# Performance work log

Measured on AMD Instinct MI355X. Metric: run time of the kernel, lower is better.

## Reference

```python
import math
import jax, jax.numpy as jnp
from jax import lax
import numpy as np

D_MODEL = 1024
BATCH = 8
SEQ = 4096
DEPTH = 2

HEAD_DIM = 64
N_HEADS = 4
MIX_WIDTH = N_HEADS * HEAD_DIM
N_MIXERS = 4
ROPE_THETA = 500000.0
ROPE_FRACTION_DEN = 4
Q_BLOCK = 128
SPARSE_Q_BLOCK = 32
DIFF_DIM = HEAD_DIM // 2
MOBA_BLOCK = 256
MOBA_TOPK = 3
NSA_CMP_LEN = 32
NSA_CMP_STRIDE = 16
NSA_SLC_BLOCK = 64
NSA_TOPN = 16
NSA_WINDOW = 512
NSA_KV_DIM = HEAD_DIM
FFN_HIDDEN = -(-8 * D_MODEL // (3 * 256)) * 256
NEG_INF = -1e30
BIG = 1e30
RMS_EPS = 1e-6
IN_SPLITS = (MIX_WIDTH,) * 10 + (NSA_KV_DIM,) * 6 + (3 * N_HEADS,)
IN_COLS = sum(IN_SPLITS)


def _rms_norm(x, g):
    xf = x.astype(jnp.float32)
    y = xf * lax.rsqrt(jnp.mean(xf * xf, axis=-1, keepdims=True) + RMS_EPS)
    return (y * g.astype(jnp.float32)).astype(x.dtype)


def _rope(x, pos):
    d = x.shape[-1]
    r = d // ROPE_FRACTION_DEN
    half = r // 2
    inv = ROPE_THETA ** (-jnp.arange(half, dtype=jnp.float32) * 2.0 / r)
    ang = pos.astype(jnp.float32)[:, None] * inv[None, :]
    cos, sin = jnp.cos(ang), jnp.sin(ang)
    xf = x.astype(jnp.float32)
    x1, x2 = xf[..., :half], xf[..., half:r]
    out = jnp.concatenate([x1 * cos - x2 * sin, x2 * cos + x1 * sin, xf[..., r:]], axis=-1)
    return out.astype(x.dtype)


def _heads(t):
    b, s, _ = t.shape
    return t.reshape(b, s, N_HEADS, -1).transpose(0, 2, 1, 3)


def _merge_heads(o):
    b, h, s, d = o.shape
    return o.transpose(0, 2, 1, 3).reshape(b, s, h * d)


def _masked_softmax(s, mask):
    s = jnp.where(mask, s.astype(jnp.float32), NEG_INF)
    m = jnp.max(s, axis=-1, keepdims=True)
    e = jnp.where(mask, jnp.exp(s - m), 0.0)
    return e / jnp.maximum(jnp.sum(e, axis=-1, keepdims=True), 1e-30)


def _sweep(fn, seq, blk):
    return lax.map(fn, jnp.arange(seq // blk, dtype=jnp.int32) * blk)


def _unblock(y):
    n, b, h, c, d = y.shape
    return jnp.transpose(y, (1, 2, 0, 3, 4)).reshape(b, h, n * c, d)


def _stick_breaking(q, k, v):
    b, h, s, d = q.shape
    scale = 1.0 / math.sqrt(d)
    kpos = jnp.arange(s, dtype=jnp.int32)

    def blk(c0):
        qb = lax.dynamic_slice_in_dim(q, c0, Q_BLOCK, axis=2)
        z = jnp.einsum('bhqd,bhkd->bhqk', qb, k).astype(jnp.float32) * scale
        qpos = c0 + jnp.arange(Q_BLOCK, dtype=jnp.int32)
        mask = kpos[None, :] < qpos[:, None]
        log1m = jnp.where(mask, jax.nn.log_sigmoid(-z), 0.0)
        between = lax.cumsum(log1m, axis=3, reverse=True) - log1m
        a = jnp.where(mask, jnp.exp(jax.nn.log_sigmoid(z) + between), 0.0)
        return jnp.einsum('bhqk,bhkd->bhqd', a.astype(v.dtype), v)

    return _unblock(_sweep(blk, s, Q_BLOCK))


def _diff_attention(q1, q2, k1, k2, v, lam):
    b, h, s, d = q1.shape
    scale = 1.0 / math.sqrt(d)
    kpos = jnp.arange(s, dtype=jnp.int32)

    def blk(c0):
        qpos = c0 + jnp.arange(Q_BLOCK, dtype=jnp.int32)
        mask = kpos[None, :] <= qpos[:, None]
        q1b = lax.dynamic_slice_in_dim(q1, c0, Q_BLOCK, axis=2)
        q2b = lax.dynamic_slice_in_dim(q2, c0, Q_BLOCK, axis=2)
        p1 = _masked_softmax(jnp.einsum('bhqd,bhkd->bhqk', q1b, k1).astype(jnp.float32) * scale, mask)
        p2 = _masked_softmax(jnp.einsum('bhqd,bhkd->bhqk', q2b, k2).astype(jnp.float32) * scale, mask)
        p = p1 - lam * p2
        return jnp.einsum('bhqk,bhkd->bhqd', p.astype(v.dtype), v)

    return _unblock(_sweep(blk, s, Q_BLOCK))


def _moba(q, k, v):
    b, h, s, d = q.shape
    scale = 1.0 / math.sqrt(d)
    nb = -(-s // MOBA_BLOCK)
    pad = nb * MOBA_BLOCK - s
    kb = jnp.pad(k, ((0, 0), (0, 0), (0, pad), (0, 0))).reshape(b, h, nb, MOBA_BLOCK, d)
    vb = jnp.pad(v, ((0, 0), (0, 0), (0, pad), (0, 0))).reshape(b, h, nb, MOBA_BLOCK, d)
    kmean = jnp.mean(kb.astype(jnp.float32), axis=3).astype(k.dtype)
    ksel = min(MOBA_TOPK, nb - 1)
    bi = jnp.arange(b)[:, None, None, None]
    hi = jnp.arange(h)[None, :, None, None]
    blk_ids = jnp.arange(nb, dtype=jnp.int32)
    off = jnp.arange(MOBA_BLOCK, dtype=jnp.int32)
    L = MOBA_BLOCK
    C = SPARSE_Q_BLOCK

    def blk(c0):
        qb = lax.dynamic_slice_in_dim(q, c0, C, axis=2)
        qpos = c0 + jnp.arange(C, dtype=jnp.int32)
        ob = c0 // MOBA_BLOCK
        k_own = lax.dynamic_index_in_dim(kb, ob, axis=2, keepdims=False)
        v_own = lax.dynamic_index_in_dim(vb, ob, axis=2, keepdims=False)
        s_own = jnp.einsum('bhqd,bhkd->bhqk', qb, k_own).astype(jnp.float32) * scale
        m_own = jnp.broadcast_to((ob * MOBA_BLOCK + off)[None, :] <= qpos[:, None], s_own.shape)
        if ksel == 0:
            p_own = _masked_softmax(s_own, m_own).astype(v.dtype)
            return jnp.einsum('bhqk,bhkd->bhqd', p_own, v_own)
        gate = jnp.einsum('bhqd,bhnd->bhqn', qb, kmean).astype(jnp.float32)
        gate = jnp.where(blk_ids < ob, gate, NEG_INF)
        _, idx = lax.top_k(gate, ksel)
        valid = idx < ob
        k_sel = kb[bi, hi, idx]
        v_sel = vb[bi, hi, idx]
        s_sel = jnp.einsum('bhqd,bhqnkd->bhqnk', qb, k_sel).astype(jnp.float32) * scale
        m_sel = jnp.broadcast_to(valid[..., None], s_sel.shape)
        sc = jnp.concatenate([s_sel.reshape(b, h, C, ksel * L), s_own], axis=-1)
        mk = jnp.concatenate([m_sel.reshape(b, h, C, ksel * L), m_own], axis=-1)
        p = _masked_softmax(sc, mk).astype(v.dtype)
        p_sel = p[..., :ksel * L].reshape(b, h, C, ksel, L)
        p_own = p[..., ksel * L:]
        return (jnp.einsum('bhqnk,bhqnkd->bhqd', p_sel, v_sel)
                + jnp.einsum('bhqk,bhkd->bhqd', p_own, v_own))

    return _unblock(_sweep(blk, s, C))


def _nsa(q, kc_tok, vc_tok, ks, vs, kw, vw, gates, kn_g, cmp_pe, cmp_w):
    b, h, s, d = q.shape
    scale = 1.0 / math.sqrt(d)
    pos = jnp.arange(s, dtype=jnp.int32)
    C = SPARSE_Q_BLOCK
    nc = (s - NSA_CMP_LEN) // NSA_CMP_STRIDE + 1
    cstart = NSA_CMP_STRIDE * jnp.arange(nc, dtype=jnp.int32)
    widx = cstart[:, None] + jnp.arange(NSA_CMP_LEN, dtype=jnp.int32)[None, :]
    cmp_end = cstart + (NSA_CMP_LEN - 1)

    def compress(t, pe, w):
        blocks = t[:, widx] + pe
        return blocks.reshape(b, nc, NSA_CMP_LEN * d) @ w

    kc = _rope(_rms_norm(compress(kc_tok, cmp_pe[0], cmp_w[0]), kn_g[0]), cmp_end)
    vc = compress(vc_tok, cmp_pe[1], cmp_w[1])
    ns = s // NSA_SLC_BLOCK
    ntop = min(NSA_TOPN, ns)
    ks = _rope(_rms_norm(ks, kn_g[1]), pos)
    ksb = ks.reshape(b, ns, NSA_SLC_BLOCK, d)
    vsb = vs.reshape(b, ns, NSA_SLC_BLOCK, d)
    sstart = NSA_SLC_BLOCK * jnp.arange(ns, dtype=jnp.int32)
    overlap = jnp.clip(jnp.minimum(cstart[:, None] + NSA_CMP_LEN, sstart[None, :] + NSA_SLC_BLOCK)
                       - jnp.maximum(cstart[:, None], sstart[None, :]), 0, None)
    cmp_to_slc = overlap.astype(jnp.float32) / NSA_CMP_STRIDE
    slc_ids = jnp.arange(ns, dtype=jnp.int32)
    slc_off = jnp.arange(NSA_SLC_BLOCK, dtype=jnp.int32)
    bi = jnp.arange(b)[:, None, None]
    kw = _rope(_rms_norm(kw, kn_g[2]), pos)
    kw_pad = jnp.pad(kw, ((0, 0), (NSA_WINDOW, 0), (0, 0)))
    vw_pad = jnp.pad(vw, ((0, 0), (NSA_WINDOW, 0), (0, 0)))
    woff = jnp.arange(NSA_WINDOW + C, dtype=jnp.int32)

    def blk(c0):
        qb = lax.dynamic_slice_in_dim(q, c0, C, axis=2)
        qpos = c0 + jnp.arange(C, dtype=jnp.int32)
        s_c = jnp.einsum('bhqd,bnd->bhqn', qb, kc).astype(jnp.float32) * scale
        p_c = _masked_softmax(s_c, cmp_end[None, :] <= qpos[:, None])
        o_c = jnp.einsum('bhqn,bnd->bhqd', p_c.astype(vc.dtype), vc)
        imp = jnp.einsum('bhqn,nj->bqj', p_c, cmp_to_slc)
        cur = qpos // NSA_SLC_BLOCK
        forced = ((slc_ids[None, :] == 0) | (slc_ids[None, :] == cur[:, None])
                  | (slc_ids[None, :] == cur[:, None] - 1))
        allowed = slc_ids[None, :] <= cur[:, None]
        score = jnp.where(allowed, jnp.where(forced, BIG, imp), NEG_INF)
        _, idx = lax.top_k(score, ntop)
        k_sel = ksb[bi, idx]
        v_sel = vsb[bi, idx]
        kpos_sel = idx[..., None] * NSA_SLC_BLOCK + slc_off
        m_s = (kpos_sel <= qpos[None, :, None, None]).reshape(b, 1, C, ntop * NSA_SLC_BLOCK)
        s_s = jnp.einsum('bhqd,bqnkd->bhqnk', qb, k_sel).astype(jnp.float32) * scale
        p_s = _masked_softmax(s_s.reshape(b, h, C, ntop * NSA_SLC_BLOCK), m_s)
        p_s = p_s.reshape(b, h, C, ntop, NSA_SLC_BLOCK).astype(v_sel.dtype)
        o_s = jnp.einsum('bhqnk,bqnkd->bhqd', p_s, v_sel)
        kwb = lax.dynamic_slice_in_dim(kw_pad, c0, NSA_WINDOW + C, axis=1)
        vwb = lax.dynamic_slice_in_dim(vw_pad, c0, NSA_WINDOW + C, axis=1)
        kp = c0 - NSA_WINDOW + woff
        m_w = ((kp[None, :] <= qpos[:, None]) & (kp[None, :] > qpos[:, None] - NSA_WINDOW)
               & (kp[None, :] >= 0))
        s_w = jnp.einsum('bhqd,bkd->bhqk', qb, kwb).astype(jnp.float32) * scale
        o_w = jnp.einsum('bhqk,bkd->bhqd', _masked_softmax(s_w, m_w).astype(vwb.dtype), vwb)
        return (o_c, o_s, o_w)

    o_c, o_s, o_w = _sweep(blk, s, C)
    return gates[0] * _unblock(o_c) + gates[1] * _unblock(o_s) + gates[2] * _unblock(o_w)


def setup_inputs(seed: int = 0) -> dict:
    key = jax.random.key(seed)
    ks = jax.random.split(key, 21)
    D, L = D_MODEL, DEPTH

    def nrm(k, shape, scale):
        return jax.random.normal(k, shape, jnp.float32) * scale

    def gain(k, shape):
        return 1.0 + nrm(k, shape, 0.05)

    return {
        "x": nrm(ks[0], (BATCH, SEQ, D), 1.0),
        "attn_norm_g": gain(ks[1], (L, D)),
        "w_in": nrm(ks[2], (L, D, IN_COLS), D ** -0.5),
        "diff_qn_g": gain(ks[3], (L, DIFF_DIM)),
        "diff_kn_g": gain(ks[4], (L, DIFF_DIM)),
        "diff_lam": nrm(ks[5], (L, 4, DIFF_DIM), 0.1),
        "diff_subln_g": gain(ks[6], (L, HEAD_DIM)),
        "moba_qn_g": gain(ks[7], (L, HEAD_DIM)),
        "moba_kn_g": gain(ks[8], (L, HEAD_DIM)),
        "nsa_qn_g": gain(ks[9], (L, HEAD_DIM)),
        "nsa_kn_g": gain(ks[10], (L, 3, NSA_KV_DIM)),
# ... rest of the reference not shown
```

## Files before the change

kernel.hip:

```cpp
#include <hip/hip_runtime.h>
#include <hip/hip_cooperative_groups.h>
#include <cstdio>
#include <cstdint>
namespace cg = cooperative_groups;
#define PG8_LAS __attribute__((address_space(3)))
#define LAS __attribute__((address_space(3)))
#define DI __device__ __forceinline__
#ifndef GEMM_SEL
#define GEMM_SEL 0xffu
#endif
#ifndef LB2
#define LB2
#endif
#ifndef PH_MASK
#define PH_MASK 0xffffffffu
#endif
__device__ __forceinline__ int fresh_lane() { int l; asm volatile("v_mbcnt_lo_u32_b32 %0, -1, 0\n\tv_mbcnt_hi_u32_b32 %0, -1, %0" : "=v"(l)); return l; }
#ifndef DIFF_MERGED
#define DIFF_MERGED 0
#endif
#ifndef PIPE64
#define PIPE64 1
#endif
namespace pg8 {
// ... 472 lines not shown
#pragma unroll
                for (int e = 0; e < 8; ++e) { float c, s; rope_cs(pos, inv[e], c, s); v[e] = (sub == 0) ? (v[e] * c - pr[e] * s) : (v[e] * c + pr[e] * s); }
            }
        }
#pragma unroll
        for (int e = 0; e < 8; ++e) kacc[e] += v[e];
        u32x4 w; w.x = cvtpk(v[0] * qs, v[1] * qs); w.y = cvtpk(v[2] * qs, v[3] * qs); w.z = cvtpk(v[4] * qs, v[5] * qs); w.w = cvtpk(v[6] * qs, v[7] * qs);
        p0[(size_t)i * 8 * NIN / 8] = w;
    }
    if (km) {
#pragma unroll
        for (int e = 0; e < 8; ++e) { float a = kacc[e]; a += shx(a, 8, lane); a += shx(a, 16, lane); a += shx32(a, lane); kacc[e] = a; }
        if (tl == 0) { float* kmp = (float*)(P.ws + WS_KMEAN) + ((((size_t)((blk >> 6) * 4 + (sp - 12)) * 16 + ((blk >> 2) & 15)) * 4 + (blk & 3)) * 64) + 8 * sub;
            *(f32x4*)kmp = (f32x4){kacc[0], kacc[1], kacc[2], kacc[3]}; *(f32x4*)(kmp + 4) = (f32x4){kacc[4], kacc[5], kacc[6], kacc[7]}; }
    }
}
#define MFMA32(a, b, c) __builtin_amdgcn_mfma_f32_32x32x16_bf16((a), (b), (c), 0, 0, 0)
DI void prep_compress_item(const Params& P, int l, int it, LAS unsigned char* lds, int wave, int lane) {
    const bf16_t* hb = (const bf16_t*)(P.ws + WS_H);
    const int kv = it & 1, nt = (it >> 1) & 7, b = it >> 4, r = lane & 31, h = lane >> 5;
    const bf16_t* cw = (const bf16_t*)(P.ws + WS_CWT) + (size_t)(l * 2 + kv) * 64 * 2048;
    const float* pe = P.in[11] + (size_t)(l * 2 + kv) * 32 * 64;
    const int col = kv ? C_VC : C_KC, n = 32 * nt + r;
    f32x16 acc[2];
#pragma unroll
    for (int i = 0; i < 16; ++i) { acc[0][i] = 0.f; acc[1][i] = 0.f; }
#pragma unroll
    for (int jj = 0; jj < 4; ++jj) {
        const int j = 4 * wave + jj;
        int tok = 16 * n + j; tok = tok > SEQ - 1 ? SEQ - 1 : tok;
        const bf16_t* xp = hb + (size_t)(b * SEQ + tok) * NIN + col + 8 * h;
#pragma unroll
        for (int ds = 0; ds < 4; ++ds) {
            float v[8]; unpack8(*(const u32x4*)(xp + 16 * ds), v);
            const f32x4 p0 = *(const f32x4*)(pe + j * 64 + 16 * ds + 8 * h), p1 = *(const f32x4*)(pe + j * 64 + 16 * ds + 8 * h + 4);
            u32x4 w; w.x = cvtpk(v[0] + p0[0], v[1] + p0[1]); w.y = cvtpk(v[2] + p0[2], v[3] + p0[3]); w.z = cvtpk(v[4] + p1[0], v[5] + p1[1]); w.w = cvtpk(v[6] + p1[2], v[7] + p1[3]);
            const bf16x8 bfrag = __builtin_bit_cast(bf16x8, w);
            const int k0 = j * 64 + 16 * ds + 8 * h;
            const bf16x8 a0 = *(const bf16x8*)(cw + (size_t)r * 2048 + k0), a1 = *(const bf16x8*)(cw + (size_t)(32 + r) * 2048 + k0);
            acc[0] = MFMA32(a0, bfrag, acc[0]); acc[1] = MFMA32(a1, bfrag, acc[1]);
        }
    }
    LAS float* part = (LAS float*)lds;
#pragma unroll
    for (int et = 0; et < 2; ++et)
#pragma unroll
        for (int i = 0; i < 16; ++i) part[(wave * 32 + et * 16 + i) * 64 + lane] = acc[et][i];
    __syncthreads();
    if (wave == 0) {
#pragma unroll
        for (int et = 0; et < 2; ++et)
#pragma unroll
            for (int i = 0; i < 16; ++i) { float a = acc[et][i];
#pragma unroll
                for (int w = 1; w < 8; ++w) a += part[(w * 32 + et * 16 + i) * 64 + lane];
                acc[et][i] = a; }
        if (kv == 0) {
            const float* g = P.in[10] + (size_t)(l * 3 + 0) * 64;
            float ss = 0.f;
#pragma unroll
            for (int i = 0; i < 16; ++i) ss += acc[0][i] * acc[0][i] + acc[1][i] * acc[1][i];
            ss += shx32(ss, lane);
            const float rstd = 1.0f / sqrtf(ss * (1.0f / 64.0f) + RMS_EPS);
#pragma unroll
            for (int et = 0; et < 2; ++et)
#pragma unroll
                for (int i = 0; i < 16; ++i) { const int e = 32 * et + (i & 3) + 8 * (i >> 2) + 4 * h; acc[et][i] = acc[et][i] * rstd * g[e]; }
            const float pos = (float)(16 * n + 31);
#pragma unroll
            for (int i = 0; i < 4; ++i) { const int e = 4 * h + i; float c, s; rope_cs(pos, exp2f(-(float)e * 0.125f * LOG2_THETA), c, s);
                const float a = acc[0][i], bq = acc[0][i + 4]; acc[0][i] = a * c - bq * s; acc[0][i + 4] = bq * c + a * s; }
        }
        bf16_t* dst = (bf16_t*)(P.ws + (kv ? WS_VC : WS_KC)) + (size_t)(b * 256 + n) * 64;
#pragma unroll
        for (int et = 0; et < 2; ++et)
#pragma unroll
            for (int gq = 0; gq < 4; ++gq) { u32x2 w; w.x = cvtpk(acc[et][4 * gq], acc[et][4 * gq + 1]); w.y = cvtpk(acc[et][4 * gq + 2], acc[et][4 * gq + 3]);
                *(u32x2*)(dst + 32 * et + 8 * gq + 4 * h) = w; }
    }
    __syncthreads();
}
DI void prep_phase(const Params& P, int l, LAS unsigned char* lds, int G, int bx, int gw, int NGW, int wave, int lane) {
    for (int it = bx; it < 128; it += G) prep_compress_item(P, l, it, lds, wave, lane);
    for (int it = gw; it < 512 * 10; it += NGW) prep_norm_item(P, l, it, lane);
}
typedef short v4i16_t __attribute__((ext_vector_type(4)));
constexpr int KP = 144;
constexpr int TILE_B = 64 * KP;
constexpr float LOG2E = 1.4426950408889634f;
enum { MODE_DIFF = 0, MODE_MOBA = 1, MODE_NSEL = 2, MODE_NWIN = 3 };

DI s16x4 vtr(LAS const char* p) { return __builtin_bit_cast(s16x4, __builtin_amdgcn_ds_read_tr16_b64_v4i16((LAS v4i16_t*)p)); }
DI float ex2(float x) { return __builtin_amdgcn_exp2f(x); }

template <int KS0, int KS1> DI f32x16 qk_rows(LAS const char* Kl, int row0, const bf16x8 (&qf)[4], int r, int h) {
    f32x16 s;
#pragma unroll
    for (int i = 0; i < 16; ++i) s[i] = 0.f;
    LAS const char* p = Kl + (row0 + r) * KP + 16 * h;
    bf16x8 kf[4];
#pragma unroll
    for (int ks = KS0; ks < KS1; ++ks) kf[ks] = *(LAS const bf16x8*)(p + 32 * ks);
    __builtin_amdgcn_s_setprio(1);
#pragma unroll
    for (int ks = KS0; ks < KS1; ++ks) s = MFMA32(kf[ks], qf[ks], s);
    __builtin_amdgcn_s_setprio(0);
    return s;
}
DI void pv_rows(f32x16 (&o)[2], LAS const char* Vl, int row0, const bf16x8 (&pf)[2], int lane) {
    const int h = lane >> 5, i = lane & 15, grp = (lane >> 4) & 1;
    LAS const char* base = Vl + (row0 + 4 * h + (i >> 2)) * KP + grp * 32 + (i & 3) * 8;
    bf16x8 vf[2][2];
#pragma unroll
    for (int dt = 0; dt < 2; ++dt)
#pragma unroll
        for (int s2 = 0; s2 < 2; ++s2) {
            const s16x4 lo = vtr(base + (16 * s2) * KP + dt * 64), hi = vtr(base + (16 * s2 + 8) * KP + dt * 64);
            vf[dt][s2] = (bf16x8){lo[0], lo[1], lo[2], lo[3], hi[0], hi[1], hi[2], hi[3]};
        }
    __builtin_amdgcn_s_setprio(1);
#pragma unroll
    for (int s2 = 0; s2 < 2; ++s2)
#pragma unroll
        for (int dt = 0; dt < 2; ++dt) o[dt] = MFMA32(vf[dt][s2], pf[s2], o[dt]);
    __builtin_amdgcn_s_setprio(0);
}
DI void pack_p(const float (&p)[16], bf16x8 (&pf)[2]) {
#pragma unroll
    for (int s2 = 0; s2 < 2; ++s2) { u32x4 w; w.x = cvtpk(p[8 * s2], p[8 * s2 + 1]); w.y = cvtpk(p[8 * s2 + 2], p[8 * s2 + 3]); w.z = cvtpk(p[8 * s2 + 4], p[8 * s2 + 5]); w.w = cvtpk(p[8 * s2 + 6], p[8 * s2 + 7]);
        pf[s2] = __builtin_bit_cast(bf16x8, w); }
}
template <int MM> DI void smax_step(const f32x16& s, unsigned vm, float& m, float& l, f32x16 (&o)[2], bf16x8 (&pf)[2], int lane) {
    float t[16], mx = -1e30f;
#pragma unroll
    for (int i = 0; i < 16; ++i) { t[i] = (MM == 0) ? s[i] : (MM == 1 ? (vm ? s[i] : -1e30f) : (((vm >> i) & 1u) ? s[i] : -1e30f)); mx = fmaxf(mx, t[i]); }
    mx = fmaxf(mx, shx32(mx, lane));
    const float mn = (mx > m + 8.0f) ? mx : m;
    const float mref = fmaxf(mn, -1e29f);
    float p[16], rs = 0.f;
#pragma unroll
    for (int i = 0; i < 16; ++i) { p[i] = ex2(t[i] - mref); rs += p[i]; }
    rs += shx32(rs, lane);
    if (__builtin_amdgcn_ballot_w64(mn != m) != 0ull) {
        const float alpha = ex2(m - mn);
        l *= alpha;
#pragma unroll
        for (int i = 0; i < 16; ++i) { o[0][i] *= alpha; o[1][i] *= alpha; }
        m = mn;
    }
    l += rs;
    pack_p(p, pf);
}
template <int MM> DI void smax_step64(const f32x16& sa, const f32x16& sb, unsigned vm, float& m, float& l, f32x16 (&o)[2], bf16x8 (&pf)[4], int lane) {
    float mx = -1e30f;
#pragma unroll
    for (int i = 0; i < 16; ++i) mx = fmaxf(mx, fmaxf(sa[i], sb[i]));
    if (MM == 1) mx = vm ? mx : -1e30f;
    mx = fmaxf(mx, shx32(mx, lane));
    const float mn = (mx > m + 8.0f) ? mx : m;
    float mref = fmaxf(mn, -1e29f);
    if (MM == 1) mref = vm ? mref : 3e38f;
    float rs = 0.f;
    {   float pa[16]; bf16x8 t2[2];
#pragma unroll
        for (int i = 0; i < 16; ++i) { pa[i] = ex2(sa[i] - mref); rs += pa[i]; }
        pack_p(pa, t2); pf[0] = t2[0]; pf[1] = t2[1]; }
    {   float pb[16]; bf16x8 t2[2];
// ... 170 lines not shown
            }
        }
#pragma unroll 1
        for (int half = 0; half < 2; ++half) {
        const int kt = kt_lo + 2 * sti + half;
        if (kt > kt_hi) break;
        LAS char* Kl = lds + (sti & 1) * 4 * TILE_B + half * 2 * TILE_B; LAS char* Vl = Kl + TILE_B;
        bool full2 = (64 * kt + 63 <= q0w);
        if (MODE == MODE_NWIN) full2 = full2 && (64 * kt > q0w + 31 - 512);
        if (full2 && (MODE != MODE_DIFF || DIFF_MERGED)) {
            bool lsel = true;
            if (MODE == MODE_MOBA) lsel = ((sel >> (kt >> 2)) & 1ull) != 0ull;
            if (MODE == MODE_NSEL) lsel = ((sel >> kt) & 1ull) != 0ull;
            const unsigned long long selb = __builtin_amdgcn_ballot_w64(lsel);
            if (selb != 0ull) {
                const unsigned vm = lsel ? 1u : 0u; bf16x8 pf[4];
                if (MODE == MODE_DIFF) {
                    { const f32x16 sa = qk_rows<0, 2>(Kl, 0, qf, r, h), sb = qk_rows<0, 2>(Kl, 32, qf, r, h);
                      smax_step64<0>(sa, sb, vm, m1, l1, o1, pf, lane); __builtin_amdgcn_sched_barrier(0); pv_rows64(o1, Vl, pf, lane); }
                    __builtin_amdgcn_sched_barrier(0);
                    { const f32x16 sa = qk_rows<2, 4>(Kl, 0, qf, r, h), sb = qk_rows<2, 4>(Kl, 32, qf, r, h);
                      smax_step64<0>(sa, sb, vm, m2, l2, o2, pf, lane); __builtin_amdgcn_sched_barrier(0); pv_rows64(o2, Vl, pf, lane); }
                } else {
#if PIPE64
                    if (selb == ~0ull) tile64_pipe<0>(Kl, Vl, qf, vm, m1, l1, o1, r, h, lane); else tile64_pipe<1>(Kl, Vl, qf, vm, m1, l1, o1, r, h, lane);
#else
                    const f32x16 sa = qk_rows<0, 4>(Kl, 0, qf, r, h), sb = qk_rows<0, 4>(Kl, 32, qf, r, h);
                    if (selb == ~0ull) smax_step64<0>(sa, sb, vm, m1, l1, o1, pf, lane); else smax_step64<1>(sa, sb, vm, m1, l1, o1, pf, lane);
                    pv_rows64(o1, Vl, pf, lane);
#endif
                }
            }
        } else
#pragma unroll
        for (int sub = 0; sub < 2; ++sub) {
            const int kbase = 64 * kt + 32 * sub;
            if (kbase > q0w + 31) continue;
            if (MODE == MODE_NWIN && kbase + 31 <= q0w - 512) continue;
            bool full = (kbase + 31 <= q0w);
            if (MODE == MODE_NWIN) full = full && (kbase > q0w + 31 - 512);
            bool lsel = true;
            if (MODE == MODE_MOBA) lsel = ((sel >> (kbase >> 8)) & 1ull) != 0ull;
            if (MODE == MODE_NSEL) lsel = ((sel >> kt) & 1ull) != 0ull;
            const unsigned long long selb = __builtin_amdgcn_ballot_w64(lsel);
            if (selb == 0ull) continue;
            int mm; unsigned vm;
            if (full) { mm = (selb == ~0ull) ? 0 : 1; vm = lsel ? 1u : 0u; }
            else { mm = 2; vm = 0;
#pragma unroll
                for (int i = 0; i < 16; ++i) { const int kidx = kbase + (i & 3) + 8 * (i >> 2) + 4 * h; bool ok = kidx <= qpos; if (MODE == MODE_NWIN) ok = ok && (kidx > qpos - 512); vm |= ok ? (1u << i) : 0u; }
                if (!lsel) vm = 0;
                if (__builtin_amdgcn_ballot_w64(vm != 0) == 0ull) continue; }
            bf16x8 pf[2];
            if (MODE == MODE_DIFF) {
                const f32x16 s1 = qk_rows<0, 2>(Kl, 32 * sub, qf, r, h), s2 = qk_rows<2, 4>(Kl, 32 * sub, qf, r, h);
                bf16x8 pf2[2];
                if (mm == 0) { smax_step<0>(s1, vm, m1, l1, o1, pf, lane); smax_step<0>(s2, vm, m2, l2, o2, pf2, lane); }
                else { smax_step<2>(s1, vm, m1, l1, o1, pf, lane); smax_step<2>(s2, vm, m2, l2, o2, pf2, lane); }
                pv_rows(o1, Vl, 32 * sub, pf, lane);
                pv_rows(o2, Vl, 32 * sub, pf2, lane);
            } else {
                const f32x16 s = qk_rows<0, 4>(Kl, 32 * sub, qf, r, h);
                if (mm == 0) smax_step<0>(s, vm, m1, l1, o1, pf, lane); else if (mm == 1) smax_step<1>(s, vm, m1, l1, o1, pf, lane); else smax_step<2>(s, vm, m1, l1, o1, pf, lane);
                pv_rows(o1, Vl, 32 * sub, pf, lane);
            }
        }
        }
        step_done:
        if (sti + 1 < nst) ST2_STORE((sti + 1) & 1);
        __syncthreads();
    }
#undef ST2_LOAD
#undef ST2_STORE
}

DI void sb_unit(const Params& P, LAS char* lds, int b, int hd, int qb, int wave, int lane) {
    const bf16_t* hb = (const bf16_t*)(P.ws + WS_H);
    const int r = lane & 31, h = lane >> 5, q0w = 256 * qb + 32 * wave, qpos = q0w + r;
    bf16x8 qf[4]; load_q(qf, hb + (size_t)(b * SEQ + qpos) * NIN + C_SBQ + 64 * hd, h);
    const bf16_t* Kg = hb + (size_t)b * SEQ * NIN + C_SBK + 64 * hd; const bf16_t* Vg = hb + (size_t)b * SEQ * NIN + C_SBV + 64 * hd;
    LAS char* Kl = lds + wave * 9216; LAS char* Vl = Kl + 4608;
    f32x16 o[2]; zero_o(o);
    float carry = 0.f;
    u32x4 kr[2][4], vr[2][4];
#define SB_LOAD(KB, PAR) do { _Pragma("unroll") for (int jj = 0; jj < 4; ++jj) { const int ch = lane + 64 * jj, key = ch >> 3, cc = ch & 7; \
        kr[PAR][jj] = *(const u32x4*)(Kg + (size_t)((KB) + key) * NIN + 8 * cc); vr[PAR][jj] = *(const u32x4*)(Vg + (size_t)((KB) + key) * NIN + 8 * cc); } } while (0)
    SB_LOAD(q0w, 0);
    if (q0w >= 32) SB_LOAD(q0w - 32, 1);
    bool done = false;
    for (int st0 = q0w >> 5; st0 >= 0 && !done; st0 -= 2) {
#pragma unroll
    for (int par = 0; par < 2; ++par) {
        const int st = st0 - par;
        if (st < 0 || done) continue;
        const int kbase = 32 * st;
        asm volatile("" ::: "memory");
#pragma unroll
        for (int jj = 0; jj < 4; ++jj) { const int ch = lane + 64 * jj, key = ch >> 3, cc = ch & 7;
            *(LAS u32x4*)(Kl + key * KP + 16 * cc) = kr[par][jj]; *(LAS u32x4*)(Vl + key * KP + 16 * cc) = vr[par][jj]; }
        if (st >= 2) SB_LOAD(kbase - 64, par);
        LDS_WAIT(); asm volatile("" ::: "memory");
        const f32x16 s = qk_rows<0, 4>(Kl, 0, qf, r, h);
        float l1m[16], ls[16];
        unsigned vm = 0;
#pragma unroll
        for (int i = 0; i < 16; ++i) { const int kidx = kbase + (i & 3) + 8 * (i >> 2) + 4 * h; const bool ok = kidx < qpos; vm |= ok ? (1u << i) : 0u;
            const float z = s[i] * 0.125f; const float sp = fmaxf(z, 0.f) + __logf(1.0f + __expf(-fabsf(z)));
            l1m[i] = ok ? -sp : 0.f; ls[i] = z - sp; }
        float G[4], Gp[4], tot[4];
#pragma unroll
        for (int g = 0; g < 4; ++g) { G[g] = (l1m[4 * g] + l1m[4 * g + 1]) + (l1m[4 * g + 2] + l1m[4 * g + 3]); Gp[g] = shx32(G[g], lane); tot[g] = G[g] + Gp[g]; }
        float aft[4];
        aft[3] = (h == 0) ? Gp[3] : 0.f;
        aft[2] = tot[3] + ((h == 0) ? Gp[2] : 0.f);
        aft[1] = tot[3] + tot[2] + ((h == 0) ? Gp[1] : 0.f);
        aft[0] = tot[3] + tot[2] + tot[1] + ((h == 0) ? Gp[0] : 0.f);
        float p[16];
#pragma unroll
        for (int g = 0; g < 4; ++g) {
            const float base = carry + aft[g];
            const float w3 = 0.f, w2 = l1m[4 * g + 3], w1 = w2 + l1m[4 * g + 2], w0 = w1 + l1m[4 * g + 1];
            p[4 * g + 0] = ((vm >> (4 * g + 0)) & 1u) ? __expf(ls[4 * g + 0] + base + w0) : 0.f;
            p[4 * g + 1] = ((vm >> (4 * g + 1)) & 1u) ? __expf(ls[4 * g + 1] + base + w1) : 0.f;
            p[4 * g + 2] = ((vm >> (4 * g + 2)) & 1u) ? __expf(ls[4 * g + 2] + base + w2) : 0.f;
            p[4 * g + 3] = ((vm >> (4 * g + 3)) & 1u) ? __expf(ls[4 * g + 3] + base + w3) : 0.f;
        }
        carry += (tot[0] + tot[1]) + (tot[2] + tot[3]);
        bf16x8 pf[2]; pack_p(p, pf);
        pv_rows(o, Vl, 0, pf, lane);
        asm volatile("" ::: "memory");
        if (__builtin_amdgcn_ballot_w64(carry >= -120.0f) == 0ull) done = true;
    }
    }
#undef SB_LOAD
    store_o((bf16_t*)(P.ws + WS_O) + ((size_t)0 * TOK + (size_t)b * SEQ + qpos) * 256 + 64 * hd, o, h);
}

DI void diff_unit(const Params& P, int l, LAS char* lds, int b, int hd, int qb, int tid, int wave, int lane) {
    const bf16_t* hb = (const bf16_t*)(P.ws + WS_H);
    const int r = lane & 31, h = lane >> 5, q0w = 256 * qb + 32 * wave, qpos = q0w + r;
    bf16x8 qf[4]; load_q(qf, hb + (size_t)(b * SEQ + qpos) * NIN + C_DFQ + 64 * hd, h);
    Stage2 st0; flash_prefetch(st0, hb + (size_t)b * SEQ * NIN + C_DFK + 64 * hd, hb + (size_t)b * SEQ * NIN + C_DFV + 64 * hd, NIN, 0, 4 * qb + 3, tid);
    norm_rope_q<true>(qf, P.in[3] + (size_t)l * 32, 0.17677669529663687f * LOG2E, qpos & (SEQ - 1), h, lane);
    const bf16_t* Kg = hb + (size_t)b * SEQ * NIN + C_DFK + 64 * hd; const bf16_t* Vg = hb + (size_t)b * SEQ * NIN + C_DFV + 64 * hd;
    f32x16 o1[2], o2[2]; zero_o(o1); zero_o(o2);
    float m1 = -1e30f, l1 = 0.f, m2 = -1e30f, l2 = 0.f;
    flash_tiles<MODE_DIFF, true>(lds, Kg, Vg, NIN, 0, 4 * qb + 3, qf, qpos, q0w, 0ull, 1.0f, m1, l1, o1, m2, l2, o2, tid, lane, st0);
    const float* lp = P.in[5] + (size_t)l * 4 * 32;
    float s01 = (lane < 32) ? lp[lane] * lp[32 + lane] : 0.f, s23 = (lane < 32) ? lp[64 + lane] * lp[96 + lane] : 0.f;
    s01 = wave_sum(s01, lane); s23 = wave_sum(s23, lane);
    float lf = (float)l; asm volatile("" : "+v"(lf));
    const float lam_init = 0.8f - 0.6f * expf(-0.3f * lf);
    const float lam = expf(s01) - expf(s23) + lam_init;
    const float i1 = 1.0f / l1, i2 = lam / l2;
    float ss = 0.f;
#pragma unroll
    for (int dt = 0; dt < 2; ++dt)
#pragma unroll
        for (int i = 0; i < 16; ++i) { const float v = o1[dt][i] * i1 - o2[dt][i] * i2; o1[dt][i] = v; ss += v * v; }
    ss += shx32(ss, lane);
    const float rstd = (1.0f - lam_init) / sqrtf(ss * (1.0f / 64.0f) + RMS_EPS);
    const float* sg = P.in[6] + (size_t)l * 64;
#pragma unroll
    for (int dt = 0; dt < 2; ++dt)
#pragma unroll
        for (int i = 0; i < 16; ++i) o1[dt][i] = o1[dt][i] * rstd * sg[32 * dt + (i & 3) + 8 * (i >> 2) + 4 * h];
    store_o((bf16_t*)(P.ws + WS_O) + ((size_t)1 * TOK + (size_t)b * SEQ + qpos) * 256 + 64 * hd, o1, h);
}

DI void moba_unit(const Params& P, int l, LAS char* lds, int b, int hd, int qb, int tid, int wave, int lane) {
    const bf16_t* hb = (const bf16_t*)(P.ws + WS_H);
    const int r = lane & 31, h = lane >> 5, q0w = 256 * qb + 32 * wave, qpos = q0w + r;
    LAS float* kmL = (LAS float*)(lds + 8 * TILE_B);
    const float* kmg = (const float*)(P.ws + WS_KMEAN) + (size_t)(b * 4 + hd) * 16 * 4 * 64;
#pragma unroll
    for (int u = 0; u < 2; ++u) { const int e = tid + 512 * u, nb = e >> 6, d = e & 63; const float* q4 = kmg + (size_t)nb * 256 + d;
        kmL[e] = (((q4[0] + q4[64]) + q4[128]) + q4[192]) * (1.0f / 256.0f); }
    __syncthreads();
    bf16x8 qf[4]; load_q(qf, hb + (size_t)(b * SEQ + qpos) * NIN + C_MBQ + 64 * hd, h);
    Stage2 st0; flash_prefetch(st0, hb + (size_t)b * SEQ * NIN + C_MBK + 64 * hd, hb + (size_t)b * SEQ * NIN + C_MBV + 64 * hd, NIN, 0, 4 * qb + 3, tid);
    norm_rope_q<false>(qf, P.in[7] + (size_t)l * 64, 0.125f * LOG2E, qpos, h, lane);
    float qv[4][8];
#pragma unroll
    for (int ks = 0; ks < 4; ++ks) unpack8(__builtin_bit_cast(u32x4, qf[ks]), qv[ks]);
    float v0 = -3e38f, v1 = -3e38f, v2 = -3e38f; int i0 = -1, i1 = -1, i2 = -1;
#pragma unroll 1
    for (int n = 0; n < qb; ++n) {
        float g = 0.f;
#pragma unroll
        for (int ks = 0; ks < 4; ++ks) { const f32x4 a = *(LAS const f32x4*)(kmL + n * 64 + 16 * ks + 8 * h), bq = *(LAS const f32x4*)(kmL + n * 64 + 16 * ks + 8 * h + 4);
            g += (qv[ks][0] * a[0] + qv[ks][1] * a[1]) + (qv[ks][2] * a[2] + qv[ks][3] * a[3]) + (qv[ks][4] * bq[0] + qv[ks][5] * bq[1]) + (qv[ks][6] * bq[2] + qv[ks][7] * bq[3]); }
        g += shx32(g, lane);
        if (g > v0) { v2 = v1; i2 = i1; v1 = v0; i1 = i0; v0 = g; i0 = n; }
        else if (g > v1) { v2 = v1; i2 = i1; v1 = g; i1 = n; }
        else if (g > v2) { v2 = g; i2 = n; }
    }
    unsigned bm = 0;
    if (i0 >= 0) bm |= 1u << i0;
    if (i1 >= 0) bm |= 1u << i1;
    if (i2 >= 0) bm |= 1u << i2;
    bm |= 1u << qb;
    f32x16 o[2], od[2]; zero_o(o);
    float m = -1e30f, lsum = 0.f, md = 0.f, ld = 0.f;
    flash_tiles<MODE_MOBA, true>(lds, hb + (size_t)b * SEQ * NIN + C_MBK + 64 * hd, hb + (size_t)b * SEQ * NIN + C_MBV + 64 * hd, NIN, 0, 4 * qb + 3, qf, qpos, q0w,
                           (unsigned long long)bm, 1.0f, m, lsum, o, md, ld, od, tid, lane, st0);
    const float inv = 1.0f / lsum;
#pragma unroll
    for (int i = 0; i < 16; ++i) { o[0][i] *= inv; o[1][i] *= inv; }
    store_o((bf16_t*)(P.ws + WS_O) + ((size_t)2 * TOK + (size_t)b * SEQ + qpos) * 256 + 64 * hd, o, h);
}

constexpr int NSA_IMP = 73728, NSA_SELM = NSA_IMP + 65536;
DI void nsa_unit(const Params& P, int l, LAS char* lds, int b, int qt, int tid, int wave, int lane) {
    const bf16_t* hb = (const bf16_t*)(P.ws + WS_H);
    const int r = lane & 31, h = lane >> 5, hd = wave & 3, qh = wave >> 2, q0w = 64 * qt + 32 * qh, qpos = q0w + r;
    const bf16_t* hrow = hb + (size_t)(b * SEQ + qpos) * NIN;
    bf16x8 qf[4]; load_q(qf, hrow + C_NSQ + 64 * hd, h);
    norm_rope_q<false>(qf, P.in[9] + (size_t)l * 64, 0.125f * LOG2E, qpos, h, lane);
    const float g_c = sigmoidf_(bf2f(hrow[C_NSG + 0 + hd])), g_s = sigmoidf_(bf2f(hrow[C_NSG + 4 + hd])), g_w = sigmoidf_(bf2f(hrow[C_NSG + 8 + hd]));
    const float c = 1.0f;
    LAS char* kcL = lds; LAS char* vcL = lds + 256 * KP;
    LAS float* impH = (LAS float*)(lds + NSA_IMP);
    const int nst = ((4 * qt + 2) >> 5) + 1;
    {
        const bf16_t* kcg = (const bf16_t*)(P.ws + WS_KC) + (size_t)b * 256 * 64; const bf16_t* vcg = (const bf16_t*)(P.ws + WS_VC) + (size_t)b * 256 * 64;
        const int lim = 32 * nst * 8;
        u32x4 kk[4], vv[4];
#pragma unroll
        for (int it = 0; it < 4; ++it) { const int ch = tid + 512 * it; if (ch < lim) { kk[it] = *(const u32x4*)(kcg + (size_t)ch * 8); vv[it] = *(const u32x4*)(vcg + (size_t)ch * 8); } }
#pragma unroll
        for (int it = 0; it < 4; ++it) { const int ch = tid + 512 * it, key = ch >> 3, cc = ch & 7; if (ch < lim) { *(LAS u32x4*)(kcL + key * KP + 16 * cc) = kk[it]; *(LAS u32x4*)(vcL + key * KP + 16 * cc) = vv[it]; } }
    }
    __syncthreads();
    f32x16 otot[2], o[2]; zero_o(otot); zero_o(o);
    float m = -1e30f, lsum = 0.f;
    for (int st = 0; st < nst; ++st) {
        const f32x16 s = qk_rows<0, 4>(kcL, 32 * st, qf, r, h);
        float t[16], mx = -1e30f;
#pragma unroll
        for (int i = 0; i < 16; ++i) { const int n = 32 * st + (i & 3) + 8 * (i >> 2) + 4 * h; const bool ok = (16 * n + 31 <= qpos); t[i] = ok ? s[i] * c : -1e30f; mx = fmaxf(mx, t[i]); }
        mx = fmaxf(mx, shx32(mx, lane));
        const float mn = fmaxf(m, mx), alpha = ex2(m - mn);
        float rs = 0.f;
#pragma unroll
        for (int i = 0; i < 16; ++i) rs += (t[i] > -1e29f) ? ex2(t[i] - mn) : 0.f;
        rs += shx32(rs, lane);
        lsum = lsum * alpha + rs; m = mn;
    }
    const float linv = lsum > 0.f ? 1.0f / lsum : 0.f;
    float prevpc3 = 0.f;
    for (int st = 0; st < nst; ++st) {
        const f32x16 s = qk_rows<0, 4>(kcL, 32 * st, qf, r, h);
        float p[16];
#pragma unroll
        for (int i = 0; i < 16; ++i) { const int n = 32 * st + (i & 3) + 8 * (i >> 2) + 4 * h; const bool ok = (16 * n + 31 <= qpos); p[i] = ok ? ex2(s[i] * c - m) * linv : 0.f; }
        float pc[4];
#pragma unroll
        for (int g = 0; g < 4; ++g) pc[g] = shx32(p[4 * g + 3], lane);
#pragma unroll
        for (int g = 0; g < 4; ++g) {
            const float a = 2.0f * ((p[4 * g] + p[4 * g + 1]) + p[4 * g + 2]) + p[4 * g + 3];
            const float pred = (h == 1) ? pc[g] : (g > 0 ? pc[g > 0 ? g - 1 : 0] : prevpc3);
            impH[(hd * 64 + 32 * qh + r) * 64 + 8 * st + 2 * g + h] = a + pred;
        }
        prevpc3 = pc[3];
        bf16x8 pf[2]; pack_p(p, pf);
        pv_rows(o, vcL, 32 * st, pf, lane);
    }
#pragma unroll
    for (int i = 0; i < 16; ++i) { otot[0][i] = g_c * o[0][i]; otot[1][i] = g_c * o[1][i]; }
    __syncthreads();
    Stage2 stS; flash_prefetch(stS, hb + (size_t)b * SEQ * NIN + C_KS, hb + (size_t)b * SEQ * NIN + C_VS, NIN, 0, qt, tid);
    {
        LAS float* impS = (LAS float*)lds;
        LAS unsigned long long* selm = (LAS unsigned long long*)(lds + NSA_SELM);
        const int q = tid >> 3, s8 = tid & 7;
        if (qt <= 15) { if (s8 == 0) selm[q] = (2ull << qt) - 1ull; }
        else {
#pragma unroll
            for (int e = 0; e < 8; ++e) { const int J = 8 * s8 + e; impS[q * 65 + J] = ((impH[(0 * 64 + q) * 64 + J] + impH[(1 * 64 + q) * 64 + J]) + impH[(2 * 64 + q) * 64 + J]) + impH[(3 * 64 + q) * 64 + J]; }
            __syncthreads();
            unsigned bits = 0;
#pragma unroll
            for (int e = 0; e < 8; ++e) {
                const int J = 8 * s8 + e;
                if (J >= 1 && J <= qt - 2) {
                    const float v = impS[q * 65 + J]; int cnt = 0;
                    for (int J2 = 1; J2 <= qt - 2; ++J2) { const float v2 = impS[q * 65 + J2]; cnt += (v2 > v || (v2 == v && J2 < J)) ? 1 : 0; }
                    if (cnt < 13) bits |= 1u << e;
                }
            }
            unsigned lo = (s8 < 4) ? (bits << (8 * s8)) : 0u, hi = (s8 >= 4) ? (bits << (8 * (s8 - 4))) : 0u;
            lo |= shxu(lo, 1, lane); lo |= shxu(lo, 2, lane); lo |= shxu(lo, 4, lane);
            hi |= shxu(hi, 1, lane); hi |= shxu(hi, 2, lane); hi |= shxu(hi, 4, lane);
            if (s8 == 0) selm[q] = ((unsigned long long)hi << 32) | (unsigned long long)lo | 1ull | (1ull << (qt - 1)) | (1ull << qt);
        }
    }
    __syncthreads();
    const unsigned long long sel = ((LAS const unsigned long long*)(lds + NSA_SELM))[32 * qh + r];
    float md = 0.f, ld = 0.f; f32x16 od[2];
    LAS float* stash = (LAS float*)(lds + NSA_IMP) + wave * 2048 + lane;
#pragma unroll
    for (int i = 0; i < 16; ++i) { stash[i * 64] = otot[0][i]; stash[(16 + i) * 64] = otot[1][i]; }
    zero_o(o); m = -1e30f; lsum = 0.f;
    flash_tiles<MODE_NSEL, true>(lds, hb + (size_t)b * SEQ * NIN + C_KS, hb + (size_t)b * SEQ * NIN + C_VS, NIN, 0, qt, qf, qpos, q0w, sel, c, m, lsum, o, md, ld, od, tid, lane, stS);
    { const float f = g_s / lsum;
#pragma unroll
      for (int i = 0; i < 16; ++i) { stash[i * 64] += f * o[0][i]; stash[(16 + i) * 64] += f * o[1][i]; } }
    zero_o(o); m = -1e30f; lsum = 0.f;
    flash_tiles<MODE_NWIN>(lds, hb + (size_t)b * SEQ * NIN + C_KW, hb + (size_t)b * SEQ * NIN + C_VW, NIN, qt > 8 ? qt - 8 : 0, qt, qf, qpos, q0w, 0ull, c, m, lsum, o, md, ld, od, tid, lane, stS);
    { const float f = g_w / lsum;
#pragma unroll
      for (int i = 0; i < 16; ++i) { otot[0][i] = stash[i * 64] + f * o[0][i]; otot[1][i] = stash[(16 + i) * 64] + f * o[1][i]; } }
    store_o((bf16_t*)(P.ws + WS_O) + ((size_t)3 * TOK + (size_t)b * SEQ + qpos) * 256 + 64 * hd, otot, h);
// ... 134 lines not shown
```

Before: 3.973 ms.

## Drop register prefetch in stick-breaking and NSA loads, unroll prep norm loop

The stick-breaking attention loop loses its two-deep register double-buffering of K/V tiles and now loads each tile right before storing it to LDS. It also breaks out of the loop directly on early termination. The NSA compressed-KV staging changes from a fully unrolled register batch to a simple strided loop. The prep phase gets a specialized path for a grid of 256 blocks that calls the norm items directly instead of looping. These changes cut register pressure and code size, possibly improving occupancy, at the cost of exposing global load latency that the prefetch used to hide.

```diff
diff --git a/kernel.hip b/kernel.hip
--- a/kernel.hip
+++ b/kernel.hip
@@ -578,7 +578,12 @@
 }
 DI void prep_phase(const Params& P, int l, LAS unsigned char* lds, int G, int bx, int gw, int NGW, int wave, int lane) {
     for (int it = bx; it < 128; it += G) prep_compress_item(P, l, it, lds, wave, lane);
-    for (int it = gw; it < 512 * 10; it += NGW) prep_norm_item(P, l, it, lane);
+    if (G == 256) {
+        prep_norm_item(P, l, gw, lane); prep_norm_item(P, l, gw + NGW, lane);
+        if (bx >= 128) prep_norm_item(P, l, 4096 + (bx - 128) * 8 + wave, lane);
+    } else {
+        for (int it = gw; it < 512 * 10; it += NGW) prep_norm_item(P, l, it, lane);
+    }
 }
 typedef short v4i16_t __attribute__((ext_vector_type(4)));
 constexpr int KP = 144;
@@ -915,23 +920,16 @@
     LAS char* Kl = lds + wave * 9216; LAS char* Vl = Kl + 4608;
     f32x16 o[2]; zero_o(o);
     float carry = 0.f;
-    u32x4 kr[2][4], vr[2][4];
-#define SB_LOAD(KB, PAR) do { _Pragma("unroll") for (int jj = 0; jj < 4; ++jj) { const int ch = lane + 64 * jj, key = ch >> 3, cc = ch & 7; \
-        kr[PAR][jj] = *(const u32x4*)(Kg + (size_t)((KB) + key) * NIN + 8 * cc); vr[PAR][jj] = *(const u32x4*)(Vg + (size_t)((KB) + key) * NIN + 8 * cc); } } while (0)
-    SB_LOAD(q0w, 0);
-    if (q0w >= 32) SB_LOAD(q0w - 32, 1);
-    bool done = false;
-    for (int st0 = q0w >> 5; st0 >= 0 && !done; st0 -= 2) {
-#pragma unroll
-    for (int par = 0; par < 2; ++par) {
-        const int st = st0 - par;
-        if (st < 0 || done) continue;
+    for (int st = q0w >> 5; st >= 0; --st) {
         const int kbase = 32 * st;
+        u32x4 kr[4], vr[4];
+#pragma unroll
+        for (int jj = 0; jj < 4; ++jj) { const int ch = lane + 64 * jj, key = ch >> 3, cc = ch & 7;
+            kr[jj] = *(const u32x4*)(Kg + (size_t)(kbase + key) * NIN + 8 * cc); vr[jj] = *(const u32x4*)(Vg + (size_t)(kbase + key) * NIN + 8 * cc); }
         asm volatile("" ::: "memory");
 #pragma unroll
         for (int jj = 0; jj < 4; ++jj) { const int ch = lane + 64 * jj, key = ch >> 3, cc = ch & 7;
-            *(LAS u32x4*)(Kl + key * KP + 16 * cc) = kr[par][jj]; *(LAS u32x4*)(Vl + key * KP + 16 * cc) = vr[par][jj]; }
-        if (st >= 2) SB_LOAD(kbase - 64, par);
+            *(LAS u32x4*)(Kl + key * KP + 16 * cc) = kr[jj]; *(LAS u32x4*)(Vl + key * KP + 16 * cc) = vr[jj]; }
         LDS_WAIT(); asm volatile("" ::: "memory");
         const f32x16 s = qk_rows<0, 4>(Kl, 0, qf, r, h);
         float l1m[16], ls[16];
@@ -962,10 +960,8 @@
         bf16x8 pf[2]; pack_p(p, pf);
         pv_rows(o, Vl, 0, pf, lane);
         asm volatile("" ::: "memory");
-        if (__builtin_amdgcn_ballot_w64(carry >= -120.0f) == 0ull) done = true;
-    }
-    }
-#undef SB_LOAD
+        if (__builtin_amdgcn_ballot_w64(carry >= -120.0f) == 0ull) break;
+    }
     store_o((bf16_t*)(P.ws + WS_O) + ((size_t)0 * TOK + (size_t)b * SEQ + qpos) * 256 + 64 * hd, o, h);
 }
 
@@ -1057,12 +1053,8 @@
     const int nst = ((4 * qt + 2) >> 5) + 1;
     {
         const bf16_t* kcg = (const bf16_t*)(P.ws + WS_KC) + (size_t)b * 256 * 64; const bf16_t* vcg = (const bf16_t*)(P.ws + WS_VC) + (size_t)b * 256 * 64;
-        const int lim = 32 * nst * 8;
-        u32x4 kk[4], vv[4];
-#pragma unroll
-        for (int it = 0; it < 4; ++it) { const int ch = tid + 512 * it; if (ch < lim) { kk[it] = *(const u32x4*)(kcg + (size_t)ch * 8); vv[it] = *(const u32x4*)(vcg + (size_t)ch * 8); } }
-#pragma unroll
-        for (int it = 0; it < 4; ++it) { const int ch = tid + 512 * it, key = ch >> 3, cc = ch & 7; if (ch < lim) { *(LAS u32x4*)(kcL + key * KP + 16 * cc) = kk[it]; *(LAS u32x4*)(vcL + key * KP + 16 * cc) = vv[it]; } }
+        for (int ch = tid; ch < 32 * nst * 8; ch += 512) { const int key = ch >> 3, cc = ch & 7;
+            *(LAS u32x4*)(kcL + key * KP + 16 * cc) = *(const u32x4*)(kcg + (size_t)key * 64 + 8 * cc); *(LAS u32x4*)(vcL + key * KP + 16 * cc) = *(const u32x4*)(vcg + (size_t)key * 64 + 8 * cc); }
     }
     __syncthreads();
     f32x16 otot[2], o[2]; zero_o(otot); zero_o(o);
```

Result: no change. 3.949 ms (-0.6%).
